# Optimization experiments

Hardware: AMD Instinct MI355X
Metric: run time of the kernel (lower is better)

## Reference

```python
import math
import jax, jax.numpy as jnp
from jax import lax

D_MODEL = 1024
BATCH = 16
SEQ = 2048
DEPTH = 2

N_MEM = 256
CONV_CH = D_MODEL // 2
CONV_WIDTH = 31
DIFF_HEADS = 4
DIFF_HEAD_DIM = 64
DIFF_V_DIM = 2 * DIFF_HEAD_DIM
DIFF_QK = DIFF_HEADS * 2 * DIFF_HEAD_DIM
DIFF_WIDTH = DIFF_HEADS * DIFF_V_DIM
IN_COLS = 2 * CONV_CH + 2 * DIFF_QK + DIFF_WIDTH
Q_BLOCK = 128
REL_BUCKETS = 32
REL_MAX_DIST = 128
RWKV_HEAD_DIM = 64
RWKV_HEADS = D_MODEL // RWKV_HEAD_DIM
DECAY_LORA = 64
ICLR_LORA = 64
GATE_LORA = 160
GN_EPS = 64e-5
XATTN_HEADS = 4
XATTN_HEAD_DIM = D_MODEL // XATTN_HEADS
FFN_HIDDEN = 4 * D_MODEL
N_EVEN = (DEPTH + 1) // 2
N_ODD = DEPTH // 2
NORM_EPS = 1e-6


def rms_norm(x, g):
    xf = x.astype(jnp.float32)
    y = xf * lax.rsqrt(jnp.mean(jnp.square(xf), axis=-1, keepdims=True) + NORM_EPS)
    return (y * g.astype(jnp.float32)).astype(x.dtype)


def layer_norm(x, g, b, eps):
    xf = x.astype(jnp.float32)
    mu = jnp.mean(xf, axis=-1, keepdims=True)
    var = jnp.mean(jnp.square(xf - mu), axis=-1, keepdims=True)
    y = (xf - mu) * lax.rsqrt(var + eps) * g.astype(jnp.float32) + b.astype(jnp.float32)
    return y.astype(x.dtype)


def t5_bucket(rel):
    nb = REL_BUCKETS // 2
    max_exact = nb // 2
    ret = jnp.where(rel > 0, nb, 0)
    n = jnp.abs(rel)
    nf = jnp.maximum(n, 1).astype(jnp.float32)
    large = max_exact + (jnp.log(nf / max_exact) / math.log(REL_MAX_DIST / max_exact)
                         * (nb - max_exact)).astype(jnp.int32)
    large = jnp.minimum(large, nb - 1)
    return ret + jnp.where(n < max_exact, n, large)


def diff_attention(q, k, v, rel_table, lam):
    B, T = q.shape[0], q.shape[1]
    nblk = T // Q_BLOCK
    scale = DIFF_HEAD_DIM ** -0.5
    qb = q.reshape(B, nblk, Q_BLOCK, DIFF_HEADS, 2, DIFF_HEAD_DIM).transpose(1, 0, 3, 4, 2, 5)
    kt = k.transpose(0, 2, 3, 1, 4)
    vt = v.transpose(0, 2, 1, 3)
    key_pos = jnp.arange(T, dtype=jnp.int32)

    def block(args):
        q_blk, start = args
        q_pos = start + jnp.arange(Q_BLOCK, dtype=jnp.int32)
        bias = rel_table[t5_bucket(key_pos[None, :] - q_pos[:, None])]
        bias = jnp.transpose(bias, (2, 0, 1)).astype(jnp.float32)
        s = jnp.einsum('bhcqd,bhckd->bhcqk', q_blk, kt).astype(jnp.float32) * scale + bias[None, :, None]
        p = jax.nn.softmax(s, axis=-1)
        a = (p[:, :, 0] - lam * p[:, :, 1]).astype(vt.dtype)
        return jnp.einsum('bhqk,bhkv->bhqv', a, vt)

    starts = jnp.arange(nblk, dtype=jnp.int32) * Q_BLOCK
    o = lax.map(block, (qb, starts))
    return o.transpose(1, 0, 3, 2, 4).reshape(B, T, DIFF_HEADS, DIFF_V_DIM)


def conv_diff_mixer(h, w_in, w_out, conv_w, conv_b, ln_g, ln_b, lq1, lk1, lq2, lk2, subln_g, rel_table, layer_idx):
    B, T, _ = h.shape
    proj = h @ w_in
    u, q, k, v = jnp.split(proj, [2 * CONV_CH, 2 * CONV_CH + DIFF_QK, 2 * CONV_CH + 2 * DIFF_QK], axis=-1)
    u = u[..., :CONV_CH] * jax.nn.sigmoid(u[..., CONV_CH:])
    pad = CONV_WIDTH // 2
    u = lax.conv_general_dilated(u, conv_w[:, None, :].astype(u.dtype), (1,), [(pad, pad)],
                                 dimension_numbers=('NWC', 'WIO', 'NWC'),
                                 feature_group_count=CONV_CH) + conv_b
    u = jax.nn.silu(layer_norm(u, ln_g, ln_b, 1e-5))
    lam_init = 0.8 - 0.6 * math.exp(-0.3 * layer_idx)
    lam = (jnp.exp(jnp.sum(lq1.astype(jnp.float32) * lk1.astype(jnp.float32)))
           - jnp.exp(jnp.sum(lq2.astype(jnp.float32) * lk2.astype(jnp.float32))) + lam_init)
    o = diff_attention(q.reshape(B, T, DIFF_HEADS, 2, DIFF_HEAD_DIM),
                       k.reshape(B, T, DIFF_HEADS, 2, DIFF_HEAD_DIM),
                       v.reshape(B, T, DIFF_HEADS, DIFF_V_DIM), rel_table, lam)
    o = rms_norm(o, subln_g) * (1.0 - lam_init)
    mixed = jnp.concatenate([u, o.reshape(B, T, DIFF_WIDTH).astype(u.dtype)], axis=-1)
    return mixed @ w_out


def wkv7_scan(r, w, k, v, a, b, reverse):
    B, T, H, N = r.shape
    xs = tuple(jnp.moveaxis(t.astype(jnp.float32), 1, 0) for t in (r, w, k, v, a, b))

    def step(S, inp):
        r_t, w_t, k_t, v_t, a_t, b_t = inp
        sa = jnp.einsum('bhij,bhj->bhi', S, a_t)
        S = S * w_t[:, :, None, :] + sa[..., None] * b_t[:, :, None, :] + v_t[..., None] * k_t[:, :, None, :]
        return S, jnp.einsum('bhij,bhj->bhi', S, r_t)

    S0 = jnp.zeros((B, H, N, N), jnp.float32)
    _, ys = lax.scan(step, S0, xs, reverse=reverse)
    return jnp.moveaxis(ys, 0, 1)


def rwkv7_mixer(h, mu, w_r, w_k, w_v, w_o, w0, w1, w2, a0, a1, a2, g1, g2, k_k, k_a, r_k, ln_g, ln_b):
    B, T, D = h.shape
    H, N = RWKV_HEADS, RWKV_HEAD_DIM
    f32 = jnp.float32
    zero = jnp.zeros_like(h[:, :1])
    h_prev = jnp.concatenate([zero, h[:, :-1]], axis=1)
    h_next = jnp.concatenate([h[:, 1:], zero], axis=1)
    hh = 0.5 * (h_prev + h_next) - h
    xr, xw, xk, xv, xa, xg = [h + hh * mu[i] for i in range(6)]
    r = (xr @ w_r).reshape(B, T, H, N)
    k = (xk @ w_k).reshape(B, T, H, N)
    v = (xv @ w_v).reshape(B, T, H, N)
    g = jax.nn.sigmoid(xg @ g1) @ g2
    w_pre = w0[:, None, None, :] + jnp.einsum('zbtr,zrd->zbtd', jnp.tanh(jnp.einsum('btd,zdr->zbtr', xw, w1)), w2)
    w_pre = w_pre.astype(f32)
    decay = jnp.exp(-jnp.exp(-jax.nn.softplus(-w_pre) - 0.5)).reshape(2, B, T, H, N)
    a_pre = a0[:, None, None, :] + jnp.einsum('zbtr,zrd->zbtd', jnp.einsum('btd,zdr->zbtr', xa, a1), a2)
    a_rate = jax.nn.sigmoid(a_pre.astype(f32)).reshape(2, B, T, H, N)
    kf = k.astype(f32)
    kk = kf * k_k.reshape(H, N).astype(f32)
    kk = kk / jnp.maximum(jnp.sqrt(jnp.sum(jnp.square(kk), axis=-1, keepdims=True)), 1e-12)
    k_dir = kf[None] * (1.0 + (a_rate - 1.0) * k_a.reshape(H, N).astype(f32))
    y_f = wkv7_scan(r, decay[0], k_dir[0], v, -kk, kk * a_rate[0], reverse=False)
    y_b = wkv7_scan(r, decay[1], k_dir[1], v, -kk, kk * a_rate[1], reverse=True)
    y = layer_norm(y_f + y_b, ln_g.reshape(H, N), ln_b.reshape(H, N), GN_EPS)
    bonus = jnp.sum(r.astype(f32)[None] * k_dir * r_k.astype(f32), axis=(0, 4))[..., None] * v.astype(f32)
    out = (y + bonus).reshape(B, T, D).astype(h.dtype) * g
    return out @ w_o


def cross_attention(h, m, w_q, w_kv, w_o):
    B, T, D = h.shape
    M = m.shape[1]
    q = (h @ w_q).reshape(B, T, XATTN_HEADS, XATTN_HEAD_DIM)
    kv = (m @ w_kv).reshape(B, M, 2, XATTN_HEADS, XATTN_HEAD_DIM)
    k, v = kv[:, :, 0], kv[:, :, 1]
    s = jnp.einsum('bqhd,bkhd->bhqk', q, k).astype(jnp.float32) * (XATTN_HEAD_DIM ** -0.5)
    p = jax.nn.softmax(s, axis=-1).astype(v.dtype)
    o = jnp.einsum('bhqk,bkhd->bqhd', p, v).reshape(B, T, D)
    return o @ w_o


def squared_relu_mlp(h, w_up, w_down):
    return jnp.square(jax.nn.relu(h @ w_up)) @ w_down


def setup_inputs(seed: int = 0) -> dict:
    key = jax.random.key(seed)
    ks = iter(jax.random.split(key, 64))
    D = D_MODEL

    def nrm(shape, scale):
        return scale * jax.random.normal(next(ks), shape, jnp.float32)

    def gain(shape):
        return 1.0 + nrm(shape, 0.02)

    def unif(shape, lo, hi):
        return jax.random.uniform(next(ks), shape, jnp.float32, lo, hi)

    return {
        'x': nrm((BATCH, SEQ, D), 1.0),
        'mem': nrm((BATCH, N_MEM, D), 1.0),
        'rel_bias_table': nrm((REL_BUCKETS, DIFF_HEADS), 0.5),
        'norm_mix': gain((DEPTH, D)),
        'norm_xattn': gain((DEPTH, D)),
        'norm_mem': gain((DEPTH, D)),
        'norm_ffn': gain((DEPTH, D)),
        'norm_final': gain((D,)),
        'ab_w_in': nrm((N_EVEN, D, IN_COLS), D ** -0.5),
        'ab_w_out': nrm((N_EVEN, CONV_CH + DIFF_WIDTH, D), (CONV_CH + DIFF_WIDTH) ** -0.5),
        'conv_w': nrm((N_EVEN, CONV_WIDTH, CONV_CH), CONV_WIDTH ** -0.5),
        'conv_b': nrm((N_EVEN, CONV_CH), 0.02),
        'conv_ln_g': gain((N_EVEN, CONV_CH)),
        'conv_ln_b': nrm((N_EVEN, CONV_CH), 0.02),
        'diff_lq1': nrm((N_EVEN, DIFF_HEAD_DIM), 0.1),
        'diff_lk1': nrm((N_EVEN, DIFF_HEAD_DIM), 0.1),
        'diff_lq2': nrm((N_EVEN, DIFF_HEAD_DIM), 0.1),
        'diff_lk2': nrm((N_EVEN, DIFF_HEAD_DIM), 0.1),
        'diff_subln_g': gain((N_EVEN, DIFF_V_DIM)),
        'rwkv_mu': unif((N_ODD, 6, D), 0.0, 1.0),
        'rwkv_w_r': nrm((N_ODD, D, D), D ** -0.5),
        'rwkv_w_k': nrm((N_ODD, D, D), D ** -0.5),
        'rwkv_w_v': nrm((N_ODD, D, D), D ** -0.5),
        'rwkv_w_o': nrm((N_ODD, D, D), D ** -0.5),
        'rwkv_w0': unif((N_ODD, 2, D), -4.0, 1.0),
        'rwkv_w1': nrm((N_ODD, 2, D, DECAY_LORA), D ** -0.5),
        'rwkv_w2': nrm((N_ODD, 2, DECAY_LORA, D), 0.1 * DECAY_LORA ** -0.5),
        'rwkv_a0': nrm((N_ODD, 2, D), 0.1),
        'rwkv_a1': nrm((N_ODD, 2, D, ICLR_LORA), D ** -0.5),
        'rwkv_a2': nrm((N_ODD, 2, ICLR_LORA, D), 0.5 * ICLR_LORA ** -0.5),
        'rwkv_g1': nrm((N_ODD, D, GATE_LORA), D ** -0.5),
        'rwkv_g2': nrm((N_ODD, GATE_LORA, D), GATE_LORA ** -0.5),
        'rwkv_k_k': 0.85 + nrm((N_ODD, D), 0.02),
        'rwkv_k_a': gain((N_ODD, D)),
        'rwkv_r_k': nrm((N_ODD, RWKV_HEADS, RWKV_HEAD_DIM), 0.1),
        'rwkv_ln_g': gain((N_ODD, D)),
        'rwkv_ln_b': nrm((N_ODD, D), 0.02),
        'xattn_w_q': nrm((DEPTH, D, D), D ** -0.5),
        'xattn_w_kv': nrm((DEPTH, D, 2 * D), D ** -0.5),
        'xattn_w_o': nrm((DEPTH, D, D), D ** -0.5),
        'ffn_w_up': nrm((DEPTH, D, FFN_HIDDEN), D ** -0.5),
        'ffn_w_down': nrm((DEPTH, FFN_HIDDEN, D), FFN_HIDDEN ** -0.5),
    }


def reference(x, mem, rel_bias_table, norm_mix, norm_xattn, norm_mem, norm_ffn, norm_final,
              ab_w_in, ab_w_out, conv_w, conv_b, conv_ln_g, conv_ln_b,
              diff_lq1, diff_lk1, diff_lq2, diff_lk2, diff_subln_g,
              rwkv_mu, rwkv_w_r, rwkv_w_k, rwkv_w_v, rwkv_w_o, rwkv_w0, rwkv_w1, rwkv_w2,
              rwkv_a0, rwkv_a1, rwkv_a2, rwkv_g1, rwkv_g2, rwkv_k_k, rwkv_k_a, rwkv_r_k,
              rwkv_ln_g, rwkv_ln_b, xattn_w_q, xattn_w_kv, xattn_w_o, ffn_w_up, ffn_w_down):
    h = x
    for i in range(DEPTH):
        hn = rms_norm(h, norm_mix[i])
        j = i // 2
        if i % 2 == 0:
# ... rest of the reference not shown
```

## Files before the change

kernel.hip:

```cpp
#include <hip/hip_runtime.h>
#include <hip/hip_cooperative_groups.h>
#include <cstdio>
#include <cstdint>
namespace cg = cooperative_groups;

#ifndef MK_SINGLE
#define MK_SINGLE 1
#endif

#define LAS __attribute__((address_space(3)))
#define DI __device__ __forceinline__
typedef unsigned short bf16;
typedef short bf16x8 __attribute__((ext_vector_type(8)));
typedef short s16x4 __attribute__((ext_vector_type(4)));
typedef float f32x2 __attribute__((ext_vector_type(2)));
typedef float f32x4 __attribute__((ext_vector_type(4)));
typedef float f32x16 __attribute__((ext_vector_type(16)));
typedef unsigned u32x2 __attribute__((ext_vector_type(2)));
typedef unsigned u32x4 __attribute__((ext_vector_type(4)));

constexpr int D = 1024, NB = 16, T = 2048, M = NB * T, NMEM = 256, MMEM = NB * NMEM;
constexpr int FF = 4096;
constexpr float EPS = 1e-6f;
constexpr float LOG2E = 1.4426950408889634f;
// ... 706 lines not shown
            const u32x4 x = *(const LAS u32x4*)(F.lds + (tl + j) * CV_ROWB + cg * 16);
            const u32x4 w = *(const LAS u32x4*)(F.lds + CV_W_OFF + j * 1024 + cg * 16);
#pragma unroll
            for (int q = 0; q < 4; ++q) { acc[2 * q] += bflo(x[q]) * bflo(w[q]); acc[2 * q + 1] += bfhi(x[q]) * bfhi(w[q]); }
        }
#pragma unroll
        for (int e = 0; e < 8; ++e) y[i * 8 + e] = acc[e];
    }
    float s = 0.f;
#pragma unroll
    for (int j = 0; j < 64; ++j) s += y[j];
    s += swz_xor<1>(s); s += swz_xor<2>(s); s += swz_xor<4>(s);
    const float mean = s * (1.0f / 512.0f); float q2 = 0.f;
#pragma unroll
    for (int j = 0; j < 64; ++j) { y[j] -= mean; q2 += y[j] * y[j]; }
    q2 += swz_xor<1>(q2); q2 += swz_xor<2>(q2); q2 += swz_xor<4>(q2);
    const float rstd = 1.0f / sqrtf(q2 * (1.0f / 512.0f) + 1e-5f);
    bf16* orow = MIX + (size_t)(b * T + t0 + tl) * 1024;
#pragma unroll
    for (int i = 0; i < 8; ++i) {
        const int c0 = (chunk + 8 * i) * 8;
        const f32x4 g0 = *(const f32x4*)(lg + c0), g1 = *(const f32x4*)(lg + c0 + 4), b0 = *(const f32x4*)(lb + c0), b1 = *(const f32x4*)(lb + c0 + 4);
        f32x4 o0, o1;
#pragma unroll
        for (int e = 0; e < 4; ++e) { const float v0 = y[i * 8 + e] * rstd * g0[e] + b0[e], v1 = y[i * 8 + 4 + e] * rstd * g1[e] + b1[e]; o0[e] = v0 * sigmoidf_(v0); o1[e] = v1 * sigmoidf_(v1); }
        store8(orow + c0, o0, o1);
    }
}

constexpr int DA_KROW = 272, DA_VROW = 144, DA_KB = 64 * DA_KROW, DA_VB = 128 * DA_VROW, DA_BUF = DA_KB + DA_VB;
DI int crow(int reg, int hf) { return (reg & 3) + 8 * (reg >> 2) + 4 * hf; }
DI void diffattn_unit(const Frame& F0, int unit, const bf16* QK, const bf16* VT, const float* BIAS, const float lam, const float* subg, bf16* MIX) {
    const Frame F = fresh(F0);
    const int b = unit >> 6, h = (unit >> 4) & 3, qb = unit & 15;
    const int c = F.wave >> 2, qs = F.wave & 3, r32 = F.lane & 31, hf = F.lane >> 5;
    const int q0w = qb * 128 + qs * 32;
    const float* bias_h = BIAS + h * 4096 + 2047;
    bf16x8 Qf[4];
    { const bf16* qp = QK + (size_t)(b * T + q0w + r32) * 1024 + h * 128 + c * 64 + 8 * hf;
#pragma unroll
      for (int ks = 0; ks < 4; ++ks) Qf[ks] = *(const bf16x8*)(qp + 16 * ks); }
    const bf16* kg[2]; const bf16* vg[2]; int kl[2], vl[2];
#pragma unroll
    for (int i = 0; i < 2; ++i) { const int p = F.tid + 512 * i;
        kg[i] = QK + (size_t)(b * T + (p >> 4)) * 1024 + 512 + h * 128 + (p & 15) * 8; kl[i] = (p >> 4) * DA_KROW + (p & 15) * 16;
        vg[i] = VT + (size_t)(b * 4 + h) * (32 * 8192) + p * 8; vl[i] = DA_KB + (p >> 3) * DA_VROW + ((p & 7) >> 1) * 32 + ((p & 7) & 1) * 8; }
    u32x4 kr[2], vr[2];
#pragma unroll
    for (int i = 0; i < 2; ++i) { kr[i] = *(const u32x4*)(kg[i]); vr[i] = *(const u32x4*)(vg[i]); }
    __syncthreads();
    LAS float* const btab = (LAS float*)(F.lds + 2 * DA_BUF);
    btab[F.tid] = bias_h[F.tid - 256];
#pragma unroll
    for (int i = 0; i < 2; ++i) { *(LAS u32x4*)(F.lds + kl[i]) = kr[i]; *(LAS u32x2*)(F.lds + vl[i]) = (u32x2){vr[i].x, vr[i].y}; *(LAS u32x2*)(F.lds + vl[i] + 16) = (u32x2){vr[i].z, vr[i].w}; }
#pragma unroll
    for (int i = 0; i < 2; ++i) { kr[i] = *(const u32x4*)(kg[i] + (size_t)64 * 1024); vr[i] = *(const u32x4*)(vg[i] + 8192); }
    __syncthreads();
    f32x16 O[4];
#pragma unroll
    for (int vt = 0; vt < 4; ++vt)
#pragma unroll
        for (int i = 0; i < 16; ++i) O[vt][i] = 0.f;
    float lsum = 0.f;
    const float cbR = bias_h[91], cbL = bias_h[-91];
    const int ka = r32 * DA_KROW + c * 128 + 16 * hf;
    const int va = DA_KB + r32 * DA_VROW + 16 * hf;
    for (int kt = 0; kt < 32; ++kt) {
        const int k0 = kt * 64;
        LAS unsigned char* buf = F.lds + (kt & 1) * DA_BUF;
        const int dmin = k0 - (q0w + 31), dmax = k0 + 63 - q0w;
        const bool far = (dmin >= 91) || (dmax <= -91);
        const float cb = dmin >= 91 ? cbR : cbL;
        bf16x8 kf[8];
#pragma unroll
        for (int f = 0; f < 8; ++f) kf[f] = *(const LAS bf16x8*)(buf + ka + (f >> 2) * 32 * DA_KROW + (f & 3) * 32);
        __builtin_amdgcn_sched_barrier(0);
        f32x16 S0, S1;
        if (far) {
#pragma unroll
            for (int i = 0; i < 16; ++i) { S0[i] = cb; S1[i] = cb; }
        } else { const LAS float* tb = btab + (k0 - (q0w + r32) + 256);
#pragma unroll
            for (int i = 0; i < 16; ++i) { S0[i] = tb[crow(i, hf)]; S1[i] = tb[32 + crow(i, hf)]; }
        }
        bf16x8 vf0[8];
#pragma unroll
        for (int f = 0; f < 8; ++f) vf0[f] = *(const LAS bf16x8*)(buf + va + (f & 3) * 32 * DA_VROW + (f >> 2) * 32);
#pragma unroll
        for (int ks = 0; ks < 4; ++ks) S0 = __builtin_amdgcn_mfma_f32_32x32x16_bf16(kf[ks], Qf[ks], S0, 0, 0, 0);
#pragma unroll
        for (int ks = 0; ks < 4; ++ks) S1 = __builtin_amdgcn_mfma_f32_32x32x16_bf16(kf[4 + ks], Qf[ks], S1, 0, 0, 0);
        __builtin_amdgcn_sched_barrier(0);
        bf16x8 pa0[2], pa1[2];
        {
#pragma unroll
            for (int s2 = 0; s2 < 2; ++s2) { u32x4 pw;
#pragma unroll
                for (int i = 0; i < 8; ++i) { S0[8 * s2 + i] = fexp2(S0[8 * s2 + i]); lsum += S0[8 * s2 + i]; }
                pw.x = pk2(S0[8 * s2], S0[8 * s2 + 1]); pw.y = pk2(S0[8 * s2 + 2], S0[8 * s2 + 3]); pw.z = pk2(S0[8 * s2 + 4], S0[8 * s2 + 5]); pw.w = pk2(S0[8 * s2 + 6], S0[8 * s2 + 7]);
                pa0[s2] = __builtin_bit_cast(bf16x8, pw); }
        }
        __builtin_amdgcn_sched_barrier(0);
        bf16x8 vf1[8];
#pragma unroll
        for (int f = 0; f < 8; ++f) vf1[f] = *(const LAS bf16x8*)(buf + va + (f & 3) * 32 * DA_VROW + (2 + (f >> 2)) * 32);
#pragma unroll
        for (int f = 0; f < 8; ++f) O[f & 3] = __builtin_amdgcn_mfma_f32_32x32x16_bf16(pa0[f >> 2], vf0[f], O[f & 3], 0, 0, 0);
        {
#pragma unroll
            for (int s2 = 0; s2 < 2; ++s2) { u32x4 pw;
#pragma unroll
                for (int i = 0; i < 8; ++i) { S1[8 * s2 + i] = fexp2(S1[8 * s2 + i]); lsum += S1[8 * s2 + i]; }
                pw.x = pk2(S1[8 * s2], S1[8 * s2 + 1]); pw.y = pk2(S1[8 * s2 + 2], S1[8 * s2 + 3]); pw.z = pk2(S1[8 * s2 + 4], S1[8 * s2 + 5]); pw.w = pk2(S1[8 * s2 + 6], S1[8 * s2 + 7]);
                pa1[s2] = __builtin_bit_cast(bf16x8, pw); }
        }
        __builtin_amdgcn_sched_barrier(0);
#pragma unroll
        for (int f = 0; f < 8; ++f) O[f & 3] = __builtin_amdgcn_mfma_f32_32x32x16_bf16(pa1[f >> 2], vf1[f], O[f & 3], 0, 0, 0);
        if (kt + 1 < 32) {
            LAS unsigned char* nb = F.lds + ((kt + 1) & 1) * DA_BUF;
#pragma unroll
            for (int i = 0; i < 2; ++i) { *(LAS u32x4*)(nb + kl[i]) = kr[i]; *(LAS u32x2*)(nb + vl[i]) = (u32x2){vr[i].x, vr[i].y}; *(LAS u32x2*)(nb + vl[i] + 16) = (u32x2){vr[i].z, vr[i].w}; }
        }
        if (kt + 2 < 32) {
#pragma unroll
            for (int i = 0; i < 2; ++i) { kr[i] = *(const u32x4*)(kg[i] + (size_t)(k0 + 128) * 1024); vr[i] = *(const u32x4*)(vg[i] + (kt + 2) * 8192); }
        }
        __syncthreads();
    }
    lsum = half_sum(lsum);
    LAS float* XO = (LAS float*)F.lds;
    LAS float* LW = (LAS float*)(F.lds + 65536) + F.wave * 32;
    if (hf == 0) LW[r32] = 1.0f / lsum;
    asm volatile("s_waitcnt lgkmcnt(0)" ::: "memory");
    float il[16];
#pragma unroll
    for (int i = 0; i < 16; ++i) il[i] = LW[crow(i, hf)];
    if (c == 1) {
#pragma unroll
        for (int vt = 0; vt < 4; ++vt)
#pragma unroll
            for (int i = 0; i < 16; ++i) XO[(qs * 32 + crow(i, hf)) * 128 + vt * 32 + r32] = O[vt][i] * il[i];
    }
    __syncthreads();
    if (c == 0) {
        float ss[16];
#pragma unroll
        for (int i = 0; i < 16; ++i) ss[i] = 0.f;
#pragma unroll
        for (int vt = 0; vt < 4; ++vt)
#pragma unroll
            for (int i = 0; i < 16; ++i) { const float o = O[vt][i] * il[i] - lam * XO[(qs * 32 + crow(i, hf)) * 128 + vt * 32 + r32]; O[vt][i] = o; ss[i] += o * o; }
#pragma unroll
        for (int i = 0; i < 16; ++i) { float v = ss[i]; v += swz_xor<1>(v); v += swz_xor<2>(v); v += swz_xor<4>(v); v += swz_xor<8>(v); v += swz_xor<16>(v); ss[i] = 0.8f / sqrtf(v * (1.0f / 128.0f) + EPS); }
#pragma unroll
        for (int vt = 0; vt < 4; ++vt) {
            const float g = subg[vt * 32 + r32];
#pragma unroll
            for (int i = 0; i < 16; ++i) MIX[(size_t)(b * T + q0w + crow(i, hf)) * 1024 + 512 + h * 128 + vt * 32 + r32] = (bf16)f2bf(O[vt][i] * ss[i] * g);
        }
    }
}

DI float dpp_x1(float v) { return __builtin_bit_cast(float, __builtin_amdgcn_update_dpp(0, __builtin_bit_cast(int, v), 0xB1, 0xF, 0xF, true)); }
DI float dpp_x2(float v) { return __builtin_bit_cast(float, __builtin_amdgcn_update_dpp(0, __builtin_bit_cast(int, v), 0x4E, 0xF, 0xF, true)); }
DI float quad_sum(float v) { v += dpp_x1(v); v += dpp_x2(v); return v; }
struct ScanPtrs { const bf16 *R, *K, *V, *HD1, *W2T; const float *w0, *a0, *kk, *ka, *rk; bf16 *YF, *YB; float* BON; unsigned* ERR; };
constexpr int CS_AT = 0, CS_RT = 2304, CS_BK = 4608, CS_SMQ = 9728, CS_SMT = 11008, CS_NQ = 12288, CS_VT = 13568, CS_GL = 16640, CS_BUF = 16896;
constexpr int CS_PZ = 6 * CS_BUF;
constexpr int CS_W = CS_PZ + 4 * 4608;
constexpr int CS_WSZ = 4864;
constexpr int CS_BON = CS_W + 8 * CS_WSZ;
constexpr int CS_NS = CS_BON + 1536;
static_assert(CS_NS + 2048 + 16 <= LDS_MISC, "chunked-scan LDS map");
template <int CTRL> DI float dpp_mov0(float v) { return __builtin_bit_cast(float, __builtin_amdgcn_update_dpp(0, __builtin_bit_cast(int, v), CTRL, 0xF, 0xF, false)); }
DI float row_prefix(float v) { v += dpp_mov0<0x111>(v); v += dpp_mov0<0x112>(v); v += dpp_mov0<0x114>(v); v += dpp_mov0<0x118>(v); return v; }
DI float row_suffix(float v) { v += dpp_mov0<0x101>(v); v += dpp_mov0<0x102>(v); v += dpp_mov0<0x104>(v); v += dpp_mov0<0x108>(v); return v; }
DI bf16x8 lds16(const LAS unsigned char* p) { return *(const LAS bf16x8*)p; }
DI f32x4 mfma16(bf16x8 a, bf16x8 b, f32x4 c) { return __builtin_amdgcn_mfma_f32_16x16x32_bf16(a, b, c, 0, 0, 0); }

DI void scan_pair_mfma(const Frame& F0, int bh, const ScanPtrs& P) {
    const Frame F = fresh(F0);
    const int b = bh >> 4, h = bh & 15;
    const int z = F.wave >> 2, q4 = F.wave & 3;
    const int l15 = F.lane & 15, l4 = F.lane >> 4;
    const int te = l15, cg = l4, c4 = cg * 4;
    const int rr = z ? 15 - te : te;
    const int jl = 16 * q4 + c4;
    const int chq = h * 64 + 16 * q4;
    LAS unsigned char* const L = F.lds;
    LAS unsigned char* const wsc = L + CS_W + F.wave * CS_WSZ;
    LAS float* const scrW = (LAS float*)wsc; LAS float* const scrA = scrW + 16 * 20;
    LAS unsigned char* const ZB = wsc; LAS unsigned char* const XB = wsc + 2304; LAS unsigned char* const UB = wsc + 3072;
    LAS float* const yst = (LAS float*)(wsc + 3840);
    LAS float* const bonp = (LAS float*)(L + CS_BON);
    bf16* Y = z ? P.YB : P.YF;
    const bf16* w2p = P.W2T + (size_t)z * 65536 + (size_t)(chq + l15) * 64 + 8 * l4;
    bf16x8 Wf[2], Af[2];
#pragma unroll
    for (int ks = 0; ks < 2; ++ks) { Wf[ks] = *(const bf16x8*)(w2p + ks * 32); Af[ks] = *(const bf16x8*)(w2p + 2 * 65536 + ks * 32); }
    const f32x4 w0v = *(const f32x4*)(P.w0 + z * 1024 + chq + c4), a0v = *(const f32x4*)(P.a0 + z * 1024 + chq + c4);
    const f32x4 kkv = *(const f32x4*)(P.kk + chq + c4), kav = *(const f32x4*)(P.ka + chq + c4), rkv = *(const f32x4*)(P.rk + chq + c4);
    f32x4 kcn[4];
#pragma unroll
    for (int q = 0; q < 4; ++q) kcn[q] = *(const f32x4*)(P.kk + h * 64 + 16 * cg + q * 4);
    f32x4 Z[4];
#pragma unroll
    for (int jt = 0; jt < 4; ++jt) { const float zq = ozero(); Z[jt] = (f32x4){zq, zq, zq, zq}; }
    bf16x8 Ahw[2], Aha[2]; u32x2 r4, k4, v4; u32x4 kfull[2];
    auto do_load = [&](int c) {
        const int t0c = z ? T - 16 * (c + 1) : 16 * c; const size_t m0 = (size_t)b * T + t0c;
#pragma unroll
        for (int ks = 0; ks < 2; ++ks) { const bf16* p = P.HD1 + (m0 + l15) * 256 + z * 64 + 32 * ks + 8 * l4; Ahw[ks] = *(const bf16x8*)p; Aha[ks] = *(const bf16x8*)(p + 128); }
        const size_t off = (m0 + rr) * 1024;
        r4 = *(const u32x2*)(P.R + off + chq + c4); k4 = *(const u32x2*)(P.K + off + chq + c4); v4 = *(const u32x2*)(P.V + off + chq + c4);
        kfull[0] = ((const u32x4*)(P.K + off + h * 64 + 16 * cg))[0]; kfull[1] = ((const u32x4*)(P.K + off + h * 64 + 16 * cg))[1];
    };
    auto prep_a = [&](int c) {
        LAS unsigned char* const bp = L + (z * 3 + c % 3) * CS_BUF;
        LAS unsigned char* const pz = L + CS_PZ + (z * 2 + (c & 1)) * 4608;
        const float zq = ozero(); f32x4 dw = (f32x4){zq, zq, zq, zq}, da = dw;
#pragma unroll
        for (int ks = 0; ks < 2; ++ks) { dw = mfma16(Ahw[ks], Wf[ks], dw); da = mfma16(Aha[ks], Af[ks], da); }
#pragma unroll
        for (int rg = 0; rg < 4; ++rg) { scrW[(4 * l4 + rg) * 20 + l15] = dw[rg]; scrA[(4 * l4 + rg) * 20 + l15] = da[rg]; }
        float ssq = 0.f;
#pragma unroll
        for (int q = 0; q < 2; ++q)
#pragma unroll
            for (int w = 0; w < 4; ++w) { const float k0 = bflo(kfull[q][w]) * kcn[q * 2 + (w >> 1)][(w & 1) * 2], k1 = bfhi(kfull[q][w]) * kcn[q * 2 + (w >> 1)][(w & 1) * 2 + 1]; ssq += k0 * k0 + k1 * k1; }
        ssq += swz_xor<16>(ssq); ssq = half_sum(ssq);
        const float inv = __builtin_amdgcn_rsqf(fmaxf(ssq, 1e-24f));
        asm volatile("s_waitcnt lgkmcnt(0)" ::: "memory");
        const f32x4 wp = *(const LAS f32x4*)(scrW + rr * 20 + c4), ap = *(const LAS f32x4*)(scrA + rr * 20 + c4);
        const f32x4 kf = (f32x4){bflo(k4.x), bfhi(k4.x), bflo(k4.y), bfhi(k4.y)}, rf = (f32x4){bflo(r4.x), bfhi(r4.x), bflo(r4.y), bfhi(r4.y)}, vf = (f32x4){bflo(v4.x), bfhi(v4.x), bflo(v4.y), bfhi(v4.y)};
        f32x4 at, rt, bt, kt, bhh, khh, gl; float bon = 0.f;
#pragma unroll
        for (int j = 0; j < 4; ++j) {
            const float lw = -0.60653066f * LOG2E * sigmoidf_(wp[j] + w0v[j]);
            const float ar = sigmoidf_(ap[j] + a0v[j]);
            const float kkn = kf[j] * kkv[j] * inv;
            const float kd = kf[j] * (1.0f + (ar - 1.0f) * kav[j]);
            const float bvec = kkn * ar, avec = -kkn;
            const float pi = row_prefix(lw), su = row_suffix(lw) - lw;
            const float eI = fexp2(pi), eE = fexp2(pi - lw), eN = frcp(eI), eS = fexp2(su);
            at[j] = avec * eE; rt[j] = rf[j] * eI; bt[j] = bvec * eN; kt[j] = kd * eN; bhh[j] = bvec * eS; khh[j] = kd * eS; gl[j] = eI * eS;
            bon += rf[j] * kd * rkv[j];
        }
        const int co = jl * 2;
        { u32x2 w; w.x = pk2(at[0], at[1]); w.y = pk2(at[2], at[3]); *(LAS u32x2*)(bp + CS_AT + te * 144 + co) = w; }
        { u32x2 w; w.x = pk2(rt[0], rt[1]); w.y = pk2(rt[2], rt[3]); *(LAS u32x2*)(bp + CS_RT + te * 144 + co) = w; }
        { u32x2 w; w.x = pk2(bt[0], bt[1]); w.y = pk2(bt[2], bt[3]); *(LAS u32x2*)(pz + te * 144 + co) = w; }
        { u32x2 w; w.x = pk2(kt[0], kt[1]); w.y = pk2(kt[2], kt[3]); *(LAS u32x2*)(pz + 2304 + te * 144 + co) = w; }
#pragma unroll
        for (int j = 0; j < 4; ++j) {
            const unsigned bk = pk2(bhh[j], khh[j]);
            *(LAS bf16*)(bp + CS_BK + (jl + j) * 80 + te * 2) = (bf16)(bk & 0xffffu);
            *(LAS bf16*)(bp + CS_BK + (jl + j) * 80 + 32 + te * 2) = (bf16)(bk >> 16);
        }
        *(LAS bf16*)(bp + CS_VT + (jl + 0) * 48 + te * 2) = (bf16)(v4.x & 0xffffu); *(LAS bf16*)(bp + CS_VT + (jl + 1) * 48 + te * 2) = (bf16)(v4.x >> 16);
        *(LAS bf16*)(bp + CS_VT + (jl + 2) * 48 + te * 2) = (bf16)(v4.y & 0xffffu); *(LAS bf16*)(bp + CS_VT + (jl + 3) * 48 + te * 2) = (bf16)(v4.y >> 16);
        if (te == 0) *(LAS f32x4*)(bp + CS_GL + jl * 4) = gl;
        bon += swz_xor<16>(bon); bon = half_sum(bon);
        if (cg == 0) bonp[((z * 3 + c % 3) * 4 + q4) * 16 + rr] = bon;
    };
    LAS float* const nsm = (LAS float*)(L + CS_NS + z * 1024);
    volatile LAS unsigned* const nflag = (volatile LAS unsigned*)(L + CS_NS + 2048 + z * 8);
    auto prep_b1 = [&](int c) {
        LAS unsigned char* const bp = L + (z * 3 + c % 3) * CS_BUF;
        const LAS unsigned char* const pz = L + CS_PZ + (z * 2 + (c & 1)) * 4608;
        const LAS unsigned char* const arow = bp + CS_AT + l15 * 144 + 16 * l4;
        const LAS unsigned char* const brow = pz + l15 * 144 + 16 * l4;
        const float zq = ozero(); f32x4 Nn = (f32x4){zq, zq, zq, zq}, Qq = Nn;
#pragma unroll
        for (int ks = 0; ks < 2; ++ks) { const bf16x8 af = lds16(arow + 64 * ks); Nn = mfma16(af, lds16(brow + 64 * ks), Nn); Qq = mfma16(af, lds16(brow + 2304 + 64 * ks), Qq); }
#pragma unroll
        for (int r = 0; r < 4; ++r) nsm[(4 * l4 + r) * 16 + l15] = Nn[r];
        asm volatile("s_waitcnt lgkmcnt(0)" ::: "memory");
        if (F.lane == 0) *nflag = (unsigned)(c + 1);
#pragma unroll
        for (int r = 0; r < 4; r += 2) { const int t = 4 * l4 + r;
            const unsigned w = pk2(l15 < t ? Qq[r] : 0.f, l15 < t + 1 ? Qq[r + 1] : 0.f);
            *(LAS bf16*)(bp + CS_SMQ + t * 80 + l15 * 2) = (bf16)(w & 0xffffu); *(LAS bf16*)(bp + CS_SMQ + (t + 1) * 80 + l15 * 2) = (bf16)(w >> 16); }
    };
    auto prep_b2 = [&](int c) {
        LAS unsigned char* const bp = L + (z * 3 + c % 3) * CS_BUF;
        const LAS unsigned char* const pz = L + CS_PZ + (z * 2 + (c & 1)) * 4608;
        const LAS unsigned char* const arow = bp + CS_RT + l15 * 144 + 16 * l4;
        const LAS unsigned char* const brow = pz + l15 * 144 + 16 * l4;
        const float zq = ozero(); const f32x4 zero = (f32x4){zq, zq, zq, zq}; f32x4 Nr = zero, Qr = zero;
#pragma unroll
        for (int ks = 0; ks < 2; ++ks) { const bf16x8 af = lds16(arow + 64 * ks); Nr = mfma16(af, lds16(brow + 64 * ks), Nr); Qr = mfma16(af, lds16(brow + 2304 + 64 * ks), Qr); }
#pragma unroll
        for (int r = 0; r < 4; r += 2) { const int t = 4 * l4 + r;
            const unsigned w0 = pk2(l15 <= t ? Nr[r] : 0.f, l15 <= t + 1 ? Nr[r + 1] : 0.f), w1 = pk2(l15 <= t ? Qr[r] : 0.f, l15 <= t + 1 ? Qr[r + 1] : 0.f);
            *(LAS bf16*)(bp + CS_NQ + t * 80 + l15 * 2) = (bf16)(w0 & 0xffffu); *(LAS bf16*)(bp + CS_NQ + (t + 1) * 80 + l15 * 2) = (bf16)(w0 >> 16);
            *(LAS bf16*)(bp + CS_NQ + t * 80 + 32 + l15 * 2) = (bf16)(w1 & 0xffffu); *(LAS bf16*)(bp + CS_NQ + (t + 1) * 80 + 32 + l15 * 2) = (bf16)(w1 >> 16); }
        while (*nflag != (unsigned)(c + 1)) __builtin_amdgcn_s_sleep(1);
        asm volatile("" ::: "memory");
        f32x4 Nc, Mc;
        { const f32x4 mrow = *(const LAS f32x4*)(nsm + l15 * 16 + 4 * l4);
#pragma unroll
          for (int r = 0; r < 4; ++r) { const float n = nsm[(4 * l4 + r) * 16 + l15]; Nc[r] = (l15 < 4 * l4 + r) ? n : 0.f; Mc[r] = (4 * l4 + r < l15) ? mrow[r] : 0.f; } }
        auto prod = [&](const f32x4& lt, const f32x4& rc, f32x4 acc) __attribute__((always_inline)) {
#pragma unroll
            for (int ks = 0; ks < 4; ++ks) acc = __builtin_amdgcn_mfma_f32_16x16x4f32(lt[ks], rc[ks], acc, 0, 0, 0);
            return acc; };
        const f32x4 N2 = prod(Mc, Nc, zero), M2 = prod(Nc, Mc, zero);
        const f32x4 N4 = prod(M2, N2, zero), M4 = prod(N2, M2, zero);
        f32x4 R = prod(N4, M4, zero);
#pragma unroll
        for (int r = 0; r < 4; ++r) R[r] += (4 * l4 + r == l15) ? 1.0f : 0.0f;
        R = prod(N4, R, R); R = prod(N2, R, R); R = prod(Nc, R, R);
        { u32x2 w; w.x = pk2(R[0], R[1]); w.y = pk2(R[2], R[3]); *(LAS u32x2*)(bp + CS_SMT + l15 * 80 + 8 * l4) = w; }
    };
    auto stage_s = [&](int c) {
        const LAS unsigned char* const bp = L + (z * 3 + c % 3) * CS_BUF;
        const int q = l4, i = l15;
#pragma unroll
        for (int jt = 0; jt < 4; ++jt) { u32x2 w; w.x = pk2(Z[jt][0], Z[jt][1]); w.y = pk2(Z[jt][2], Z[jt][3]); *(LAS u32x2*)(ZB + i * 144 + (16 * jt + 4 * q) * 2) = w; }
        asm volatile("" ::: "memory");
        const bf16x8 Zb0 = lds16(ZB + i * 144 + (8 * q) * 2), Zb1 = lds16(ZB + i * 144 + (32 + 8 * q) * 2);
        const bf16x8 Vb = lds16(bp + CS_VT + (16 * q4 + i) * 48 + 8 * (q & 1) * 2);
        const LAS unsigned char* arow = bp + l15 * 144 + 8 * q * 2;
        const float zq = ozero(); const f32x4 zero = (f32x4){zq, zq, zq, zq};
        f32x4 X = mfma16(lds16(arow + CS_AT), Zb0, zero); f32x4 Yv = mfma16(lds16(arow + CS_RT), Zb0, zero);
        X = mfma16(lds16(arow + CS_AT + 64), Zb1, X); Yv = mfma16(lds16(arow + CS_RT + 64), Zb1, Yv);
        X = mfma16(lds16(bp + CS_SMQ + l15 * 80 + 16 * q), Vb, X);
        { u32x2 w; w.x = pk2(X[0], X[1]); w.y = pk2(X[2], X[3]); *(LAS u32x2*)(XB + i * 48 + 8 * q) = w; }
        asm volatile("" ::: "memory");
        const bf16x8 Xb = lds16(XB + i * 48 + 16 * (q & 1));
        const f32x4 U = mfma16(lds16(bp + CS_SMT + l15 * 80 + 16 * q), Xb, zero);
        { u32x2 w; w.x = pk2(U[0], U[1]); w.y = pk2(U[2], U[3]); *(LAS u32x2*)(UB + i * 48 + 8 * q) = w; }
        asm volatile("" ::: "memory");
        const bf16x8 Ub = lds16(UB + i * 48 + 16 * (q & 1));
        const bf16x8 UVb = q < 2 ? Ub : Vb;
        Yv = mfma16(lds16(bp + CS_NQ + l15 * 80 + 16 * q), UVb, Yv);
#pragma unroll
        for (int r = 0; r < 4; ++r) yst[(4 * q + r) * 16 + i] = Yv[r];
#pragma unroll
        for (int jt = 0; jt < 4; ++jt) { const f32x4 g = *(const LAS f32x4*)(bp + CS_GL + (16 * jt + 4 * q) * 4);
            Z[jt] = mfma16(lds16(bp + CS_BK + (16 * jt + l15) * 80 + 16 * q), UVb, Z[jt] * g); }
    };
    auto flush_y = [&](int c) {
        const int t0c = z ? T - 16 * (c + 1) : 16 * c; const int st = F.lane >> 2, i4 = (F.lane & 3) * 4;
        f32x4 yv = *(const LAS f32x4*)(yst + st * 16 + i4);
        u32x2 w; w.x = pk2(yv.x, yv.y); w.y = pk2(yv.z, yv.w);
        *(u32x2*)(Y + (size_t)(b * T + t0c + (z ? 15 - st : st)) * 1024 + chq + i4) = w;
    };
    auto bonus_flush = [&](int c) {
        if (q4 == 0 && F.lane < 16) {
            const int t0c = z ? T - 16 * (c + 1) : 16 * c; const size_t m0 = (size_t)b * T + t0c;
            const LAS float* qq = bonp + (z * 3 + c % 3) * 64 + F.lane;
            P.BON[((size_t)z * M + m0 + F.lane) * 16 + h] = (qq[0] + qq[16]) + (qq[32] + qq[48]);
        }
    };
    __syncthreads();
    for (int e = F.tid; e < 6 * 2 * 16 * 8; e += 512) { const int row = (e >> 3) & 15, tile = (e >> 7) & 1, zb = e >> 8, w = e & 7;
        *(LAS unsigned*)(L + zb * CS_BUF + (tile ? CS_SMT : CS_SMQ) + row * 80 + 32 + w * 4) = 0u; }
    const bool pa_wave = (q4 == z), pb_wave = (q4 == (z ^ 2));
    if (F.tid < 4) ((LAS unsigned*)(L + CS_NS + 2048))[F.tid] = 0u;
    constexpr int NC = T / 16;
    do_load(0); prep_a(0); do_load(1); prep_a(1);
    asm volatile("s_waitcnt lgkmcnt(0)" ::: "memory"); __builtin_amdgcn_s_barrier(); asm volatile("" ::: "memory");
    if (pa_wave) prep_b1(0);
    if (pb_wave) prep_b2(0);
    do_load(2);
    asm volatile("s_waitcnt lgkmcnt(0)" ::: "memory"); __builtin_amdgcn_s_barrier(); asm volatile("" ::: "memory");
    for (int e = 0; e < NC; ++e) {
        if (pa_wave && e + 1 < NC) prep_b1(e + 1);
        if (pb_wave && e + 1 < NC) prep_b2(e + 1);
        asm volatile("" ::: "memory");
        if (e > 0) flush_y(e - 1);
        if (e + 1 < NC) bonus_flush(e + 1);
        if (e == 0) bonus_flush(0);
#pragma unroll 1
        for (int st = 0; st < 2; ++st) {
            if ((st ^ z) == 0) {
                if (e + 2 < NC) prep_a(e + 2);
                asm volatile("" ::: "memory");
                if (e + 3 < NC) do_load(e + 3);
            } else {
                stage_s(e);
            }
            asm volatile("" ::: "memory");
        }
        asm volatile("s_waitcnt lgkmcnt(0)" ::: "memory");
        __builtin_amdgcn_s_barrier(); asm volatile("" ::: "memory");
    }
    flush_y(T / 16 - 1);
}

#define XB_TMO      128
#define XB_XCNT(j)  (256  + 64 * (j))
#define XB_XSUB(j)  (1280 + 64 * (j))
#define XB_XGEN(j)  (2304 + 64 * (j))
#define XB_TOP      3328
#define XB_TOPGEN   3392
#define XCD_BAR_WORDS 3456
#define XB_SPIN_CAP (1u << 22)
DI unsigned xb_ld(unsigned* p)              { return __hip_atomic_load(p, __ATOMIC_RELAXED, __HIP_MEMORY_SCOPE_AGENT); }
DI unsigned xb_add(unsigned* p, unsigned v) { return __hip_atomic_fetch_add(p, v, __ATOMIC_RELAXED, __HIP_MEMORY_SCOPE_AGENT); }
DI unsigned xb_xcc_id() { return (unsigned)__builtin_amdgcn_s_getreg((3 << 11) | 20) & 0xFu; }
#define XB_SPIN(cond, bar) do { unsigned _sp = 0; while (cond) { __builtin_amdgcn_s_sleep(1); \
    if ((++_sp & 255u) == 0u) { if (xb_ld(&(bar)[XB_TMO])) break; if (_sp > XB_SPIN_CAP) { atomicAdd(&(bar)[XB_TMO], 1u); break; } } } } while (0)
struct XcdBarrier { unsigned* bar; unsigned x; volatile LAS unsigned* st; };
DI XcdBarrier xcd_barrier_post(unsigned* bar, volatile LAS unsigned* st) {
    XcdBarrier b; b.bar = bar; b.x = xb_xcc_id(); b.st = st;
    if (threadIdx.x == 0) (void)xb_add(&bar[XB_XCNT(b.x)], 1u);
    return b;
}
DI void xcd_barrier_complete(unsigned* bar, unsigned x, unsigned& nloc, unsigned& nx) {
    const unsigned G = gridDim.x * gridDim.y * gridDim.z;
    unsigned sum, cnt, mine, sp = 0u;
    for (;;) {
        sum = 0u; cnt = 0u; mine = 0u;
#pragma unroll
        for (unsigned j = 0; j < 16; ++j) { const unsigned c = xb_ld(&bar[XB_XCNT(j)]); sum += c; cnt += (c > 0u) ? 1u : 0u; mine = (j == x) ? c : mine; }
        if (sum == G) break;
        __builtin_amdgcn_s_sleep(1);
        if ((++sp & 255u) == 0u) { if (xb_ld(&bar[XB_TMO])) break; if (sp > XB_SPIN_CAP) { atomicAdd(&bar[XB_TMO], 1u); break; } }
    }
    nloc = mine > 0u ? mine : 1u; nx = cnt > 0u ? cnt : 1u;
}
DI void xcd_barrier(const XcdBarrier& b) {
    asm volatile("s_waitcnt vmcnt(0)" ::: "memory");
    __syncthreads();
    if (threadIdx.x == 0) {
        unsigned* bar = b.bar;
        __builtin_amdgcn_s_waitcnt(0);
        unsigned nloc = b.st[0], nx = b.st[1];
        if (nloc == 0u) { xcd_barrier_complete(bar, b.x, nloc, nx); b.st[0] = nloc; b.st[1] = nx; }
        const unsigned old = xb_add(&bar[XB_XSUB(b.x)], 1u);
        const unsigned gen = old / nloc;
        if (old + 1u == (gen + 1u) * nloc) {
            __builtin_amdgcn_fence(__ATOMIC_RELEASE, "agent");
            asm volatile("s_waitcnt vmcnt(0)" ::: "memory");
            const unsigned og = xb_add(&bar[XB_TOP], 1u);
            const unsigned tg = og / nx;
            if (og + 1u == (tg + 1u) * nx) xb_add(&bar[XB_TOPGEN], 1u);
            else XB_SPIN(xb_ld(&bar[XB_TOPGEN]) == tg, bar);
            __builtin_amdgcn_fence(__ATOMIC_ACQUIRE, "agent");
            xb_add(&bar[XB_XGEN(b.x)], 1u);
            asm volatile("s_waitcnt vmcnt(0)" ::: "memory");
        } else {
            XB_SPIN(xb_ld(&bar[XB_XGEN(b.x)]) == gen, bar);
            __builtin_amdgcn_fence(__ATOMIC_ACQUIRE, "agent");
            asm volatile("s_waitcnt vmcnt(0)" ::: "memory");
        }
    }
    __syncthreads();
}

#ifndef MK_PROG
#define MK_PROG 0,3,4,5,7,8,10,11,12,13,16,14,15,17,19,20,22,23,24
#endif
__constant__ int PROG[] = {MK_PROG};
constexpr int NPH = sizeof(PROG) / sizeof(int);
template <int TYPE> struct PreSched {
    static constexpr int AJT = 1 << 30; static constexpr size_t ajump = 0;
    const bf16* KV; const bf16* W; int G, c;
    DI bool next(int i, Unit& u) const {
        const long L = (long)i * G + c; if (L >= 512) return false;
        const int rem = (int)L, i2 = rem >> 8, b = (rem >> 4) & 15, hh = (rem >> 2) & 3, t4 = rem & 3;
        u.pm = 0; u.pn = 0;
        const bf16* kvp = KV + (size_t)(b * 256) * 4096 + i2 * 2048 + hh * 256;
        const bf16* wp = W + (size_t)i2 * 1024 * 1024 + (size_t)(t4 * 256) * 1024 + hh * 256;
        if (TYPE == 0) { u.pa = (const char*)kvp; u.pb = (const char*)wp; u.z = (i2 << 30) | (b * 1048576 + hh * 256 * 1024 + t4 * 256); }
        else { u.pa = (const char*)wp; u.pb = (const char*)(kvp + 1024); u.z = (i2 << 30) | (16 * 1048576 + b * 1048576 + t4 * 256 * 1024 + hh * 256); }
        return true;
    }
};

__global__ void __launch_bounds__(512, 2) mk_fwd(Args a) {
    extern __shared__ __attribute__((aligned(16))) unsigned char lds_raw[];
    Frame F;
    F.lds = (LAS unsigned char*)lds_raw;
    F.tid = threadIdx.x; F.lane = F.tid & 63; F.wave = __builtin_amdgcn_readfirstlane(F.tid >> 6);
    F.gw = blockIdx.x * 8 + F.wave; F.ngw = gridDim.x * 8; F.ws = a.ws;
    cg::grid_group grid = cg::this_grid();
    volatile LAS unsigned* MISC = (volatile LAS unsigned*)(F.lds + LDS_MISC);
    if (F.tid < 2) MISC[F.tid] = 0u;
    __syncthreads();
    (void)xcd_barrier_post((unsigned*)(a.ws + WS_BAR), MISC);

    for (int pi = a.ph_lo; pi < a.ph_hi; ++pi) {
        const int ph = PROG[pi];
        const int G = opq(gridDim.x), cblk = opq(blockIdx.x);
        unsigned char* ws = a.ws + (size_t)opq(0);
        float* RS = (float*)(ws + WS_RS);
        bf16* SA = (bf16*)(ws + WS_SA); bf16* SB = (bf16*)(ws + WS_SB);
        bf16* H = (bf16*)a.out;
        const int li = ph >= 18 ? 1 : 0;
        int cp = ph; if (ph >= 18 && ph <= 23) cp = ph - 12;
#ifndef PH_MASK
#define PH_MASK 0xffffffffu
#endif
        if (!((PH_MASK >> cp) & 1u)) cp = 99;
        switch (cp) {
        case 0: phase_prologue(F, a, ws); break;
        case 3: {
            { pg8::PlainSched S{SA, (const bf16*)(ws + WS_WIN), 1024, 1024, M / 256, 8, G, cblk, 30, 0};
              EpiInProj E{(bf16*)(ws + WS_GLU), SB, RS};
              pg8::gemm_phase(F.lds, 1024, 1024, 1024, S, E); }
            { pg8::PlainSched S{(const bf16*)(ws + WS_WIN) + (size_t)2048 * 1024, SA, 1024, 1024, 2, M / 256, G, cblk, 30, 0};
              EpiVT E{(bf16*)(ws + WS_VT), RS};
              pg8::gemm_phase(F.lds, 1024, 1024, 1024, S, E); }
                    {

            pg8::PlainSched S{(const bf16*)(ws + WS_MEMB), (const bf16*)(ws + WS_WKV), 1024, 1024, MMEM / 256, 16, G, cblk, 30, 0};
            EpiRowScale<0> E{(bf16*)(ws + WS_KV), 4096, (const float*)(ws + WS_RSMEM), nullptr};
            pg8::gemm_phase(F.lds, 1024, 1024, 1024, S, E);
                    }
        } break;
        case 4: {
            const float lam = ((const float*)(ws + WS_LAM))[0];
            for (int u = cblk; u < 1024; u += G) diffattn_unit(F, u, SB, (const bf16*)(ws + WS_VT), (const float*)(ws + WS_BIAS), lam, a.in[opq(I_SUBLN)], (bf16*)(ws + WS_MIX));
            __syncthreads();
            conv_load_weights(F, a.in[opq(I_CONVW)]);
            for (int u = cblk; u < 512; u += G) conv_unit(F, u, (const bf16*)(ws + WS_GLU), a.in[opq(I_CONVB)], a.in[opq(I_CLNG)], a.in[opq(I_CLNB)], (bf16*)(ws + WS_MIX));
            __syncthreads();
                    {

            EpiPre E{(bf16*)(ws + WS_G0)};
            { PreSched<0> S{(const bf16*)(ws + WS_KV), (const bf16*)(ws + WS_WQN), G, cblk}; pg8::gemm_phase(F.lds, 256, 4096, 1024, S, E); }
            { PreSched<1> S{(const bf16*)(ws + WS_KV), (const bf16*)(ws + WS_WXO), G, cblk}; pg8::gemm_phase(F.lds, 256, 1024, 4096, S, E); }
                    }
        } break;
        case 5: {
            pg8::PlainSched S{(const bf16*)(ws + WS_MIX), (const bf16*)(ws + WS_WOUT), 1024, 1024, M / 256, 4, G, cblk, 30, 0};
            EpiResid E{a.in[opq(I_X)], nullptr, H, (float*)(ws + WS_PS)};
            pg8::gemm_phase(F.lds, 1024, 1024, 1024, S, E);
        } break;
        case 7: {
            pg8::PlainSched S{H, (const bf16*)(ws + (li ? WS_G1 : WS_G0)), 1024, 1024, M / 256, 4, G, cblk, 3, (size_t)1048576};
            EpiSoftmax E{SB, (const float*)(ws + WS_PS)};
            pg8::gemm_phase(F.lds, 1024, 1024, 1024, S, E);
        } break;
        case 8: {
            pg8::PlainSched S{SB, (const bf16*)(ws + (li ? WS_VW1 : WS_VW0)), 1024, 1024, M / 256, 4, G, cblk, 3, (size_t)1048576};
            EpiResid E{nullptr, H, H, (float*)(ws + WS_PS)};
            pg8::gemm_phase(F.lds, 1024, 1024, 1024, S, E);
        } break;
        case 10: {
            pg8::PlainSched S{H, (const bf16*)(ws + WS_WUP) + (size_t)li * 4096 * 1024, 1024, 1024, M / 256, 16, G, cblk, 30, 0};
            EpiRowScale<2> E{(bf16*)(ws + WS_HID), 4096, nullptr, (const float*)(ws + WS_PS)};
            pg8::gemm_phase(F.lds, 1024, 1024, 1024, S, E);
        } break;
        case 11: {
            pg8::PlainSched S{(const bf16*)(ws + WS_HID), (const bf16*)(ws + WS_WDN) + (size_t)li * 1024 * 4096, 4096, 4096, M / 256, 4, G, cblk, 30, 0};
            EpiResid E{nullptr, H, li ? SA : H, nullptr};
            pg8::gemm_phase(F.lds, 4096, 4096, 4096, S, E);
        } break;
        case 12: phase_rwkv_shift(F, H, a.in[opq(I_NMIX)] + 1024, a.in[opq(I_MU)], (bf16*)(ws + WS_XR), (bf16*)a.out + (size_t)M * 1024, (bf16*)(ws + WS_XV), (bf16*)(ws + WS_HH)); break;
        case 13: {
            pg8::SelSched<4, 1 << 30> S{(const bf16*)a.out + (size_t)M * 1024, (const bf16*)(ws + WS_XV), (const bf16*)(ws + WS_WBIG) + (size_t)1024 * 1024, 1024, 1024, M / 256, 8, 4, G, cblk, 0};
            EpiRwkv E{(bf16*)(ws + WS_R), (bf16*)(ws + WS_K), (bf16*)(ws + WS_V), (bf16*)(ws + WS_HD1), (bf16*)(ws + WS_HD2)};
            pg8::gemm_phase(F.lds, 1024, 1024, 1024, S, E);
        } break;
        case 16: {
            EpiRwkv E{(bf16*)(ws + WS_R), (bf16*)(ws + WS_K), (bf16*)(ws + WS_V), (bf16*)(ws + WS_HD1), (bf16*)(ws + WS_HD2)};
            { pg8::SelSched<0, 1 << 30> S{(const bf16*)(ws + WS_XR), (const bf16*)(ws + WS_XR), (const bf16*)(ws + WS_WBIG), 1024, 1024, M / 256, 4, 4, G, cblk, 0};
              pg8::gemm_phase(F.lds, 1024, 1024, 1024, S, E); }
            { pg8::SelSched<12, 16> S{(const bf16*)(ws + WS_XR), (const bf16*)(ws + WS_XR), (const bf16*)(ws + WS_WLORA), 1024, 2048, M / 256, 2, 2, G, cblk, ((size_t)M * 1024 - 1024) * 2};
              pg8::gemm_phase(F.lds, 2048, 1024, 2048, S, E); }
        } break;
        case 14: {
            ScanPtrs P{(const bf16*)(ws + WS_R), (const bf16*)(ws + WS_K), (const bf16*)(ws + WS_V), (const bf16*)(ws + WS_HD1), (const bf16*)(ws + WS_W2T),
                       a.in[opq(I_W0)], a.in[opq(I_A0)], a.in[opq(I_KK)], a.in[opq(I_KA)], a.in[opq(I_RK)], (bf16*)(ws + WS_YF), (bf16*)(ws + WS_YB), (float*)(ws + WS_BONUS), (unsigned*)(ws + WS_BAR + 32768)};
            for (int bh = cblk; bh < 256; bh += G) scan_pair_mfma(F, bh, P);
            __syncthreads();
        } break;
        case 15: {
            pg8::PlainSched S{(const bf16*)(ws + WS_HD2), (const bf16*)(ws + WS_G2T), 256, 256, M / 256, 4, G, cblk, 30, 0};
            EpiGateComb E{(const bf16*)(ws + WS_YF), (const bf16*)(ws + WS_YB), (const bf16*)(ws + WS_V), (const float*)(ws + WS_BONUS), a.in[opq(I_LNG)], a.in[opq(I_LNB)], (bf16*)(ws + WS_COMB)};
            pg8::gemm_phase(F.lds, 256, 256, 256, S, E);
        } break;
        case 17: {
            pg8::PlainSched S{(const bf16*)(ws + WS_COMB), (const bf16*)(ws + WS_WRO), 1024, 1024, M / 256, 4, G, cblk, 30, 0};
            EpiResid E{nullptr, H, H, (float*)(ws + WS_PS)};
            pg8::gemm_phase(F.lds, 1024, 1024, 1024, S, E);
        } break;
        case 24: {
            float osc = 1.0f;
            phase_final_norm(F, SA, a.out, a.in[opq(I_NFINAL)], osc);
        } break;
        default: break;
        }
        if (pi + 1 < a.ph_hi) {
            if (a.ph_lo < 0) grid.sync();
            { XcdBarrier xb; xb.bar = (unsigned*)(ws + WS_BAR); xb.x = xb_xcc_id(); xb.st = (volatile LAS unsigned*)(F.lds + LDS_MISC); xcd_barrier(xb); }
        }
    }
}

extern "C" void kernel_launch(void* const* d_in, const int* in_sizes, int n_in, void* d_out, int out_size, void* d_ws, size_t ws_size, hipStream_t stream) {
    static int grid = 0;
    if (grid == 0) {
        if (n_in != N_IN || in_sizes[0] != M * D || out_size != M * D || ws_size < WS_NEED) {
            fprintf(stderr, "kernel_launch: unexpected problem (n_in %d, in0 %d, out %d, ws %zu); nothing launched\n", n_in, n_in > 0 ? in_sizes[0] : -1, out_size, ws_size); grid = -1; return; }
        int dev = 0, cus = 0, per_cu = 0;
        if (hipGetDevice(&dev) != hipSuccess || hipDeviceGetAttribute(&cus, hipDeviceAttributeMultiprocessorCount, dev) != hipSuccess) { grid = -1; return; }
        if (hipFuncSetAttribute((const void*)mk_fwd, hipFuncAttributeMaxDynamicSharedMemorySize, LDS_BYTES) != hipSuccess) { fprintf(stderr, "kernel_launch: hipFuncSetAttribute failed\n"); grid = -1; return; }
        if (hipOccupancyMaxActiveBlocksPerMultiprocessor(&per_cu, (const void*)mk_fwd, 512, LDS_BYTES) != hipSuccess || per_cu < 1) { fprintf(stderr, "kernel_launch: occupancy query says %d\n", per_cu); (void)hipGetLastError(); grid = -1; return; }
        grid = cus;
    }
    if (grid < 0) return;
    if (hipMemsetAsync((char*)d_ws + WS_BAR, 0, 65536, stream) != hipSuccess) { fprintf(stderr, "kernel_launch: memset failed\n"); return; }
    Args a{};
    for (int i = 0; i < N_IN; ++i) a.in[i] = (const float*)d_in[i];
    a.out = (float*)d_out; a.ws = (unsigned char*)d_ws;
#if MK_SINGLE
    a.ph_lo = 0; a.ph_hi = NPH;
    void* params[] = {&a};
    hipError_t e = hipLaunchCooperativeKernel((const void*)mk_fwd, dim3(grid), dim3(512), params, LDS_BYTES, stream);
    if (e != hipSuccess) fprintf(stderr, "kernel_launch: cooperative launch failed: %s\n", hipGetErrorString(e));
#else
    for (int ph = 0; ph < NPH; ++ph) { a.ph_lo = ph; a.ph_hi = ph + 1; hipLaunchKernelGGL(mk_fwd, dim3(grid), dim3(512), LDS_BYTES, stream, a); }
#endif
}
```

Measured before the change: 3.086 ms.

## Use split-bf16 MFMA for chunk inverse and move flushes into idle substage

Replaces the f32 16x16x4 MFMA chain computing the chunk's triangular inverse with a bf16 MFMA scheme. Operands are split into hi/lo bf16 halves, and the (I+N)(I+N^2)(I+N^4)... product is restructured so fewer, wider MFMAs are issued. It also moves flush_y and bonus_flush into the substage where a wave group would otherwise only do prep/load, overlapping them with the other group's stage_s. Precision of the inverse drops somewhat, since the P-chain multiplications use only the hi bf16 part.

New measurement: 3.079 ms, median of 2. About the same (-0.2%).

```diff
diff --git a/kernel.hip b/kernel.hip
--- a/kernel.hip
+++ b/kernel.hip
@@ -1032,16 +1032,30 @@
         { const f32x4 mrow = *(const LAS f32x4*)(nsm + l15 * 16 + 4 * l4);
 #pragma unroll
           for (int r = 0; r < 4; ++r) { const float n = nsm[(4 * l4 + r) * 16 + l15]; Nc[r] = (l15 < 4 * l4 + r) ? n : 0.f; Mc[r] = (4 * l4 + r < l15) ? mrow[r] : 0.f; } }
-        auto prod = [&](const f32x4& lt, const f32x4& rc, f32x4 acc) __attribute__((always_inline)) {
-#pragma unroll
-            for (int ks = 0; ks < 4; ++ks) acc = __builtin_amdgcn_mfma_f32_16x16x4f32(lt[ks], rc[ks], acc, 0, 0, 0);
-            return acc; };
-        const f32x4 N2 = prod(Mc, Nc, zero), M2 = prod(Nc, Mc, zero);
-        const f32x4 N4 = prod(M2, N2, zero), M4 = prod(N2, M2, zero);
-        f32x4 R = prod(N4, M4, zero);
-#pragma unroll
-        for (int r = 0; r < 4; ++r) R[r] += (4 * l4 + r == l15) ? 1.0f : 0.0f;
-        R = prod(N4, R, R); R = prod(N2, R, R); R = prod(Nc, R, R);
+        auto split = [&](const f32x4& x) __attribute__((always_inline)) {
+            u32x4 w; w.x = pk2(x[0], x[1]); w.y = pk2(x[2], x[3]);
+            w.z = pk2(x[0] - __builtin_bit_cast(float, w.x << 16), x[1] - __builtin_bit_cast(float, w.x & 0xffff0000u));
+            w.w = pk2(x[2] - __builtin_bit_cast(float, w.y << 16), x[3] - __builtin_bit_cast(float, w.y & 0xffff0000u));
+            return w; };
+        auto opA = [&](const u32x4& w) __attribute__((always_inline)) { return __builtin_bit_cast(bf16x8, w); };
+        auto opBh = [&](const u32x4& w) __attribute__((always_inline)) { return __builtin_bit_cast(bf16x8, (u32x4){w.x, w.y, w.x, w.y}); };
+        auto opBl = [&](const u32x4& w) __attribute__((always_inline)) { return __builtin_bit_cast(bf16x8, (u32x4){w.z, w.w, 0u, 0u}); };
+        auto hi2 = [&](const f32x4& x) __attribute__((always_inline)) { const unsigned a = pk2(x[0], x[1]), b = pk2(x[2], x[3]); return __builtin_bit_cast(bf16x8, (u32x4){a, b, a, b}); };
+        f32x4 P1 = Mc;
+#pragma unroll
+        for (int r = 0; r < 4; ++r) P1[r] += (4 * l4 + r == l15) ? 1.0f : 0.0f;
+        const u32x4 nw = split(Nc), mw = split(Mc);
+        f32x4 N2 = mfma16(opA(mw), opBh(nw), zero), M2 = mfma16(opA(nw), opBh(mw), zero);
+        N2 = mfma16(opA(mw), opBl(nw), N2); M2 = mfma16(opA(nw), opBl(mw), M2);
+        const u32x4 n2w = split(N2), m2w = split(M2);
+        f32x4 N4 = mfma16(opA(m2w), opBh(n2w), zero), M4 = mfma16(opA(n2w), opBh(m2w), zero);
+        const f32x4 P2 = mfma16(opA(n2w), hi2(P1), P1);
+        N4 = mfma16(opA(m2w), opBl(n2w), N4); M4 = mfma16(opA(n2w), opBl(m2w), M4);
+        const u32x4 n4w = split(N4), m4w = split(M4);
+        f32x4 N8 = mfma16(opA(m4w), opBh(n4w), zero);
+        const f32x4 P4 = mfma16(opA(n4w), hi2(P2), P2);
+        N8 = mfma16(opA(m4w), opBl(n4w), N8);
+        const f32x4 R = mfma16(opA(split(N8)), hi2(P4), P4);
         { u32x2 w; w.x = pk2(R[0], R[1]); w.y = pk2(R[2], R[3]); *(LAS u32x2*)(bp + CS_SMT + l15 * 80 + 8 * l4) = w; }
     };
     auto stage_s = [&](int c) {
@@ -1101,15 +1115,16 @@
         if (pa_wave && e + 1 < NC) prep_b1(e + 1);
         if (pb_wave && e + 1 < NC) prep_b2(e + 1);
         asm volatile("" ::: "memory");
-        if (e > 0) flush_y(e - 1);
-        if (e + 1 < NC) bonus_flush(e + 1);
-        if (e == 0) bonus_flush(0);
 #pragma unroll 1
         for (int st = 0; st < 2; ++st) {
             if ((st ^ z) == 0) {
                 if (e + 2 < NC) prep_a(e + 2);
                 asm volatile("" ::: "memory");
                 if (e + 3 < NC) do_load(e + 3);
+                asm volatile("" ::: "memory");
+                { const int fe = z ? e : e - 1; if (fe >= 0) flush_y(fe); }
+                if (e + 1 < NC) bonus_flush(e + 1);
+                if (e == 0) bonus_flush(0);
             } else {
                 stage_s(e);
             }
@@ -1118,7 +1133,7 @@
         asm volatile("s_waitcnt lgkmcnt(0)" ::: "memory");
         __builtin_amdgcn_s_barrier(); asm volatile("" ::: "memory");
     }
-    flush_y(T / 16 - 1);
+    if (z == 0) flush_y(T / 16 - 1);
 }
 
 #define XB_TMO      128
```
